# Kernel optimization log

Measured on AMD Instinct MI355X. Metric: run time of the kernel, lower is better.

The kernel has to match this reference:

```python
"""Hybrid decoder layer: parallel head groups (Hymba-style) mixing a causal LongNet-style
dilated sliding-window attention group with a chunked causal gMLP spatial-gating group,
sandwich RMSNorm, dense SwiGLU FFN, and Gemma-3n-style gated per-layer input embeddings.

Inputs:  x (BATCH, SEQ, D_MODEL) float32, p (DEPTH, BATCH, SEQ, PLE_DIM) float32, plus
         per-layer parameters stacked on a leading DEPTH axis.
Output:  (BATCH, SEQ, D_MODEL).
"""
import jax, jax.numpy as jnp
from jax import lax

D_MODEL = 1024
BATCH = 4
SEQ = 8192
DEPTH = 1

PLE_DIM = 256
MIX_WIDTH = D_MODEL
ATTN_WIDTH = MIX_WIDTH // 2
SGU_WIDTH = MIX_WIDTH - ATTN_WIDTH
HEAD_DIM = 64
N_ATTN_HEADS = ATTN_WIDTH // HEAD_DIM
N_SGU_GROUPS = 4
SGU_GROUP_DIM = SGU_WIDTH // N_SGU_GROUPS
SGU_CHUNK = 128
DILATION_PAIRS = ((128, 1), (512, 4), (2048, 16))
QBLK = 128
D_FF = ((8 * D_MODEL + 3 * 256 - 1) // (3 * 256)) * 256
PROJ_COLS = 3 * ATTN_WIDTH + 2 * SGU_WIDTH
EPS = 1e-6
NEG = -1e30


def rmsnorm(x, g):
    xf = x.astype(jnp.float32)
    y = xf * lax.rsqrt(jnp.mean(xf * xf, axis=-1, keepdims=True) + EPS)
    return (y * g.astype(jnp.float32)).astype(x.dtype)


def layernorm(x, g, b):
    xf = x.astype(jnp.float32)
    mu = jnp.mean(xf, axis=-1, keepdims=True)
    xc = xf - mu
    y = xc * lax.rsqrt(jnp.mean(xc * xc, axis=-1, keepdims=True) + EPS)
    return (y * g.astype(jnp.float32) + b.astype(jnp.float32)).astype(x.dtype)


def dilated_branch(q, k, v, slopes, window, dilation):
    """Causal dilated sliding window: query t attends to t - j*dilation, j = 0..window//dilation.
    q, k, v: (B, H, S, hd) float32. Returns out (B, H, S, hd), lse (B, H, S)."""
    B, H, S, hd = q.shape
    span = dilation * QBLK
    s_pad = -(-S // span) * span
    M = s_pad // dilation
    nb = M // QBLK
    n_steps = window // dilation
    pad = ((0, 0), (0, 0), (0, s_pad - S), (0, 0))

    def to_blocks(t):
        t = jnp.pad(t, pad).reshape(B, H, M, dilation, hd).transpose(0, 1, 3, 2, 4)
        return t.reshape(B, H, dilation, nb, QBLK, hd)

    def with_prev(t):
        prev = jnp.pad(t, ((0, 0), (0, 0), (0, 0), (1, 0), (0, 0), (0, 0)))[:, :, :, :-1]
        return jnp.concatenate([prev, t], axis=-2)

    qb = to_blocks(q)
    kc = with_prev(to_blocks(k))
    vc = with_prev(to_blocks(v))
    s = jnp.einsum('bhrnqc,bhrnkc->bhrnqk', qb, kc)

    qi = jnp.arange(QBLK)[:, None]
    ki = jnp.arange(2 * QBLK)[None, :]
    steps = QBLK + qi - ki
    blk = jnp.arange(nb)[:, None, None]
    valid = (steps >= 0) & (steps <= n_steps) & (blk * QBLK - QBLK + ki >= 0)
    dist = (jnp.clip(steps, 0, None) * dilation).astype(jnp.float32)
    bias = -slopes[:, None, None] * dist[None]
    s = s + bias[None, :, None, None]
    s = jnp.where(valid[None, None, None], s, NEG)
    mx = jnp.max(s, axis=-1, keepdims=True)
    e = jnp.exp(s - mx)
    den = jnp.sum(e, axis=-1)
    o = jnp.einsum('bhrnqk,bhrnkc->bhrnqc', e, vc) / den[..., None]
    lse = mx[..., 0] + jnp.log(den)
    o = o.reshape(B, H, dilation, M, hd).transpose(0, 1, 3, 2, 4).reshape(B, H, s_pad, hd)[:, :, :S]
    lse = lse.reshape(B, H, dilation, M).transpose(0, 1, 3, 2).reshape(B, H, s_pad)[:, :, :S]
    return o, lse


def dilated_attention(q, k, v):
    """q, k, v: (B, S, ATTN_WIDTH). Mixture of dilations merged by softmax denominators."""
    B, S, _ = q.shape
    dtype = q.dtype

    def heads(t):
        return t.reshape(B, S, N_ATTN_HEADS, HEAD_DIM).transpose(0, 2, 1, 3).astype(jnp.float32)

    qh = heads(q) * (HEAD_DIM ** -0.5)
    kh, vh = heads(k), heads(v)
    slopes = 2.0 ** (-8.0 * (jnp.arange(N_ATTN_HEADS, dtype=jnp.float32) + 1.0) / N_ATTN_HEADS)
    outs, lses = [], []
    for window, dilation in DILATION_PAIRS:
        o, l = dilated_branch(qh, kh, vh, slopes, window, dilation)
        outs.append(o)
        lses.append(l)
    w = jax.nn.softmax(jnp.stack(lses, axis=0), axis=0)
    out = jnp.sum(w[..., None] * jnp.stack(outs, axis=0), axis=0)
    return out.transpose(0, 2, 1, 3).reshape(B, S, ATTN_WIDTH).astype(dtype)


def spatial_gating(u, z, ln_g, ln_b, w_s, b_s):
    """Chunked causal gMLP spatial gating unit. u, z: (B, S, SGU_WIDTH)."""
    B, S, _ = u.shape
    nc = S // SGU_CHUNK
    u = jax.nn.gelu(u).reshape(B, S, N_SGU_GROUPS, SGU_GROUP_DIM)
    z = jax.nn.gelu(z).reshape(B, S, N_SGU_GROUPS, SGU_GROUP_DIM)
    z = layernorm(z, ln_g, ln_b)
    zc = z.reshape(B, nc, SGU_CHUNK, N_SGU_GROUPS, SGU_GROUP_DIM)
    causal = jnp.tril(jnp.ones((SGU_CHUNK, SGU_CHUNK), dtype=w_s.dtype))
    wm = w_s * causal[None]
    mixed = jnp.einsum('gij,bnjgc->bnigc', wm, zc) + b_s.T[None, None, :, :, None]
    out = u * mixed.reshape(B, S, N_SGU_GROUPS, SGU_GROUP_DIM)
    return out.reshape(B, S, SGU_WIDTH)


def setup_inputs(seed: int = 0) -> dict:
    key = jax.random.key(seed)
    ks = jax.random.split(key, 20)
    f32 = jnp.float32

    def nrm(k, shape, scale):
        return jax.random.normal(k, shape, f32) * scale

    def gain(k, shape):
        return 1.0 + 0.05 * jax.random.normal(k, shape, f32)

    L = DEPTH
    return {
        "x": jax.random.normal(ks[0], (BATCH, SEQ, D_MODEL), f32),
        "p": jax.random.normal(ks[1], (DEPTH, BATCH, SEQ, PLE_DIM), f32),
        "ln_pre_mix": gain(ks[2], (L, D_MODEL)),
        "w_in": nrm(ks[3], (L, D_MODEL, PROJ_COLS), D_MODEL ** -0.5),
        "sgu_ln_g": gain(ks[4], (L, SGU_GROUP_DIM)),
        "sgu_ln_b": nrm(ks[5], (L, SGU_GROUP_DIM), 0.02),
        "w_spatial": nrm(ks[6], (L, N_SGU_GROUPS, SGU_CHUNK, SGU_CHUNK), SGU_CHUNK ** -0.5),
        "b_spatial": gain(ks[7], (L, N_SGU_GROUPS, SGU_CHUNK)),
        "attn_out_norm": gain(ks[8], (L, ATTN_WIDTH)),
        "sgu_out_norm": gain(ks[9], (L, SGU_WIDTH)),
        "w_out": nrm(ks[10], (L, MIX_WIDTH, D_MODEL), MIX_WIDTH ** -0.5),
        "ln_post_mix": gain(ks[11], (L, D_MODEL)),
        "ln_pre_ffn": gain(ks[12], (L, D_MODEL)),
        "w_gate_up": nrm(ks[13], (L, D_MODEL, 2 * D_FF), D_MODEL ** -0.5),
        "w_down": nrm(ks[14], (L, D_FF, D_MODEL), D_FF ** -0.5),
        "ln_post_ffn": gain(ks[15], (L, D_MODEL)),
        "w_pe_gate": nrm(ks[16], (L, D_MODEL, D_MODEL), D_MODEL ** -0.5),
        "b_pe_gate": nrm(ks[17], (L, D_MODEL), 0.02),
        "w_pe_proj": nrm(ks[18], (L, PLE_DIM, D_MODEL), PLE_DIM ** -0.5),
    }


def reference(x, p, ln_pre_mix, w_in, sgu_ln_g, sgu_ln_b, w_spatial, b_spatial,
              attn_out_norm, sgu_out_norm, w_out, ln_post_mix, ln_pre_ffn, w_gate_up,
              w_down, ln_post_ffn, w_pe_gate, b_pe_gate, w_pe_proj):
    h = x
    splits = [ATTN_WIDTH, 2 * ATTN_WIDTH, 3 * ATTN_WIDTH, 3 * ATTN_WIDTH + SGU_WIDTH]
    for i in range(DEPTH):
        a = rmsnorm(h, ln_pre_mix[i])
        proj = a @ w_in[i]
        q, k, v, u, z = jnp.split(proj, splits, axis=-1)
        attn = dilated_attention(q, k, v)
        sgu = spatial_gating(u, z, sgu_ln_g[i], sgu_ln_b[i], w_spatial[i], b_spatial[i])
        groups = jnp.concatenate([rmsnorm(attn, attn_out_norm[i]),
                                  rmsnorm(sgu, sgu_out_norm[i])], axis=-1)
        mixed = groups @ w_out[i]
        h = h + rmsnorm(mixed, ln_post_mix[i])
        f = rmsnorm(h, ln_pre_ffn[i])
        g, up = jnp.split(f @ w_gate_up[i], 2, axis=-1)
        y = (jax.nn.silu(g) * up) @ w_down[i]
        h = h + rmsnorm(y, ln_post_ffn[i])
        gate = jax.nn.sigmoid(h @ w_pe_gate[i] + b_pe_gate[i])
        h = h + gate * (p[i] @ w_pe_proj[i])
    return h
```

## Files before the change

### kernel.hip

```cpp
#include <hip/hip_runtime.h>
#include <hip/hip_cooperative_groups.h>
#include <cstdio>
#include <cstdint>
namespace cg = cooperative_groups;
namespace pg8 {
#define PG8_LAS __attribute__((address_space(3)))
typedef unsigned short bf16_t;
typedef short bf16x8 __attribute__((ext_vector_type(8)));
typedef float f32x4 __attribute__((ext_vector_type(4)));
typedef unsigned u32x4 __attribute__((ext_vector_type(4)));
constexpr int BM = 256, BK = 64, HALF = 128, HTB = HALF * BK * 2  , STAGE_BYTES = 8 * HTB, NXCD = 8, WGM = 8;

__host__ __device__ __forceinline__ int lds_byte(int r, int c) { const int st = (r >> 4) * 2 + (c >> 5), rr = r & 15, cc = c & 31, ob = rr * 64 + cc * 2; return st * 1024 + (ob ^ (((ob >> 9) & 1) << 5)); }
__host__ __device__ __forceinline__ void stage_rc(int b, int& R, int& C) { const int st = b / 1024, sb = b % 1024, swz = sb ^ (((sb >> 9) & 1) << 5); R = (st >> 1) * 16 + swz / 64; C = (st & 1) * 32 + (swz % 64) / 2; }
__host__ __device__ __forceinline__ int perm32(int rho) { const int n = rho >> 4, i = rho & 15; return 8 * (i >> 2) + 4 * n + (i & 3); }

struct Unit { int pm, pn; };
struct Gemm { const bf16_t* A; const bf16_t* Bt; int M, N, K; };

struct StaticOrder {
    int nM, nN, nwg, G, c;
    __host__ __device__ void init(int M, int N, int G_, int c_) { nM = M / BM; nN = N / BM; nwg = nM * nN; G = G_; c = c_; }
    __host__ __device__ bool next(int i, Unit& u) const {
        const long L = (long)i * G + c; if (L >= nwg) return false;
        int wgid = (int)L; { const int q = nwg / NXCD, r = nwg % NXCD, xcd = wgid % NXCD, off = wgid / NXCD; wgid = (xcd < r ? xcd * (q + 1) : r * (q + 1) + (xcd - r) * q) + off; }
        const int nig = WGM * nN, gid = wgid / nig, fm = gid * WGM, gsz = (nM - fm) < WGM ? (nM - fm) : WGM;
        u.pm = fm + ((wgid % nig) % gsz); u.pn = (wgid % nig) / gsz; return true;
    }
    __device__ __forceinline__ void a_ready(const Unit&) const {}
    __device__ __forceinline__ void done(const Unit&) const {}
};

__device__ __forceinline__ unsigned cvt_pk_bf16(float lo, float hi) { unsigned r; asm volatile("v_cvt_pk_bf16_f32 %0, %1, %2" : "=v"(r) : "v"(lo), "v"(hi)); return r; }
typedef unsigned u32x2 __attribute__((ext_vector_type(2)));
__device__ __forceinline__ int lane_id_asm() { int l; asm volatile("v_mbcnt_lo_u32_b32 %0, -1, 0\n\tv_mbcnt_hi_u32_b32 %0, -1, %0" : "=v"(l)); return l; }
__device__ __forceinline__ float gelu_tanh(float x) {
    const float u = 0.7978845608028654f * (x + 0.044715f * x * x * x);
    const float e = __builtin_amdgcn_exp2f(-2.885390081777927f * u);
    return x * __builtin_amdgcn_rcpf(1.0f + e);
}
__device__ __forceinline__ float sigmoid_f(float x) { return __builtin_amdgcn_rcpf(1.0f + __builtin_amdgcn_exp2f(-1.4426950408889634f * x)); }

template <int MODE> struct EpiBf16M {
    static constexpr bool PERM = true, AFTER_DRAIN = false;
    bf16_t* O; int ldc;
    __device__ __forceinline__ void operator()(const f32x4 (&acc)[2][2][4][2], const Unit& u, int wr, int wc, int fr, int fq) const {
        const int row0 = u.pm * BM + wr * 64 + fr, col0 = u.pn * BM + wc * 32 + 8 * fq;
        const int mode = (MODE == 1) ? (u.pn < 2 ? 1 : (u.pn >= 6 ? 2 : 0)) : 0;
#pragma unroll
        for (int ai = 0; ai < 2; ++ai)
#pragma unroll
            for (int m = 0; m < 4; ++m) { bf16_t* rowp = O + (size_t)(row0 + ai * HALF + m * 16) * ldc + col0;
#pragma unroll
                for (int bj = 0; bj < 2; ++bj) { f32x4 v0 = acc[ai][bj][m][0], v1 = acc[ai][bj][m][1];
                    if (mode == 1) { v0 = v0 * 0.125f; v1 = v1 * 0.125f; }
                    else if (mode == 2) {
#pragma unroll
                        for (int e = 0; e < 4; ++e) { v0[e] = gelu_tanh(v0[e]); v1[e] = gelu_tanh(v1[e]); } }
                    u32x4 w; w.x = cvt_pk_bf16(v0[0], v0[1]); w.y = cvt_pk_bf16(v0[2], v0[3]); w.z = cvt_pk_bf16(v1[0], v1[1]); w.w = cvt_pk_bf16(v1[2], v1[3]);
                    *(u32x4*)(rowp + bj * HALF) = w; } }
    }
};
struct EpiSwiglu {
    static constexpr bool PERM = true, AFTER_DRAIN = false;
    bf16_t* O; int ldc;
    __device__ __forceinline__ void operator()(const f32x4 (&acc)[2][2][4][2], const Unit& u, int wr, int wc, int fr, int fq) const {
        const int row0 = u.pm * BM + wr * 64 + fr, col0 = u.pn * HALF + wc * 32 + 8 * fq;
#pragma unroll
        for (int ai = 0; ai < 2; ++ai)
#pragma unroll
            for (int m = 0; m < 4; ++m) { bf16_t* rowp = O + (size_t)(row0 + ai * HALF + m * 16) * ldc + col0;
                f32x4 r0, r1;
#pragma unroll
                for (int e = 0; e < 4; ++e) { const float g0 = acc[ai][0][m][0][e], g1 = acc[ai][0][m][1][e];
                    r0[e] = g0 * sigmoid_f(g0) * acc[ai][1][m][0][e]; r1[e] = g1 * sigmoid_f(g1) * acc[ai][1][m][1][e]; }
                u32x4 w; w.x = cvt_pk_bf16(r0[0], r0[1]); w.y = cvt_pk_bf16(r0[2], r0[3]); w.z = cvt_pk_bf16(r1[0], r1[1]); w.w = cvt_pk_bf16(r1[2], r1[3]);
                *(u32x4*)rowp = w; }
    }
};
struct EpiF32 {
    static constexpr bool PERM = false, AFTER_DRAIN = false;
    float* O; int ldc;
    __device__ __forceinline__ void operator()(const f32x4 (&acc)[2][2][4][2], const Unit& u, int wr, int wc, int fr, int fq) const {
        const int row0 = u.pm * BM + wr * 64 + fr, col0 = u.pn * BM + wc * 32 + 4 * fq;
#pragma unroll
        for (int ai = 0; ai < 2; ++ai)
#pragma unroll
            for (int m = 0; m < 4; ++m) { float* rowp = O + (size_t)(row0 + ai * HALF + m * 16) * ldc + col0;
#pragma unroll
                for (int bj = 0; bj < 2; ++bj)
#pragma unroll
                    for (int n = 0; n < 2; ++n) *(f32x4*)(rowp + bj * HALF + n * 16) = acc[ai][bj][m][n]; }
    }
};
struct EpiFinal {
    static constexpr bool PERM = false, AFTER_DRAIN = false;
    const float* H2; const bf16_t* PE; const float* bias; float* O; int ldc;
    __device__ __forceinline__ void operator()(const f32x4 (&acc)[2][2][4][2], const Unit& u, int wr, int wc, int fr, int fq) const {
        const int row0 = u.pm * BM + wr * 64 + fr, col0 = u.pn * BM + wc * 32 + 4 * fq;
        f32x4 bv[2][2];
#pragma unroll
        for (int bj = 0; bj < 2; ++bj)
#pragma unroll
            for (int n = 0; n < 2; ++n) bv[bj][n] = *(const f32x4*)(bias + col0 + bj * HALF + n * 16);
#pragma unroll
        for (int ai = 0; ai < 2; ++ai)
#pragma unroll
            for (int m = 0; m < 4; ++m) { const size_t off = (size_t)(row0 + ai * HALF + m * 16) * ldc + col0;
#pragma unroll
                for (int bj = 0; bj < 2; ++bj)
#pragma unroll
                    for (int n = 0; n < 2; ++n) { const size_t o2 = off + bj * HALF + n * 16;
                        const f32x4 h = *(const f32x4*)(H2 + o2); const u32x2 pw = *(const u32x2*)(PE + o2);
                        f32x4 pe; pe[0] = __uint_as_float(pw.x << 16); pe[1] = __uint_as_float(pw.x & 0xffff0000u); pe[2] = __uint_as_float(pw.y << 16); pe[3] = __uint_as_float(pw.y & 0xffff0000u);
                        const f32x4 a = acc[ai][bj][m][n] + bv[bj][n]; f32x4 o;
#pragma unroll
                        for (int e = 0; e < 4; ++e) o[e] = h[e] + sigmoid_f(a[e]) * pe[e];
                        *(f32x4*)(O + o2) = o; } }
    }
};

template <class Epi, class Sched, bool ALIGN_EPI = false, bool SP2 = false>
__device__ __forceinline__ void gemm_phase(PG8_LAS unsigned char* lds, const Gemm g, const Sched& S, const Epi& E, const int wave_id) {
    const int wid = wave_id, lane = lane_id_asm(), tid = wid * 64 + lane, wr = wid >> 2, wc = wid & 3, fr = lane & 15, fq = lane >> 4;
    const int K = g.K, nt = K / BK;
    unsigned voffA[2], voffB[2];
#pragma unroll
    for (int i = 0; i < 2; ++i) { int R, C; stage_rc(tid * 16 + i * 8192, R, C); const int Rb = Epi::PERM ? ((R & ~31) + perm32(R & 31)) : R;
        voffA[i] = (unsigned)(R * K + C) * 2u; voffB[i] = (unsigned)(Rb * K + C) * 2u; }
    const size_t kstep = (size_t)(BK * 2);
    const size_t hstep = (size_t)HALF * K * 2;
    const size_t tstep = 2 * hstep;
    const unsigned ldsw = (unsigned)wid * 1024u;
    const int aoff = lds_byte(wr * 64 + fr, fq * 8), boff = lds_byte(wc * 32 + fr, fq * 8);
#define PG8_SA(b, h) (((b) * 2 + (h)) * HTB)
#define PG8_SB(b, h) ((4 + (b) * 2 + (h)) * HTB)
#define PG8_STAGE(bufoff, gbase, voff) do { _Pragma("unroll") for (int _i = 0; _i < 2; ++_i) \
        __builtin_amdgcn_global_load_lds((const unsigned*)((const char*)(gbase) + (voff)[_i]), (PG8_LAS unsigned*)(lds + (bufoff) + ldsw + _i * 8192), 16, 0, 0); } while (0)
#define PG8_LDA(dst, b, h) do { _Pragma("unroll") for (int m = 0; m < 4; ++m) _Pragma("unroll") for (int k = 0; k < 2; ++k) dst[m][k] = *(const PG8_LAS bf16x8*)(lds + PG8_SA(b, h) + aoff + m * 2048 + k * 1024); } while (0)
#define PG8_LDB(dst, b, h) do { _Pragma("unroll") for (int n = 0; n < 2; ++n) _Pragma("unroll") for (int k = 0; k < 2; ++k) dst[n][k] = *(const PG8_LAS bf16x8*)(lds + PG8_SB(b, h) + boff + n * 2048 + k * 1024); } while (0)
#define PG8_MMA(ai, bj, At, Bt) do { __builtin_amdgcn_s_setprio(1); _Pragma("unroll") for (int m = 0; m < 4; ++m) _Pragma("unroll") for (int n = 0; n < 2; ++n) _Pragma("unroll") for (int k = 0; k < 2; ++k) \
        acc[ai][bj][m][n] = __builtin_amdgcn_mfma_f32_16x16x32_bf16(Bt[n][k], At[m][k], acc[ai][bj][m][n], 0, 0, 0); __builtin_amdgcn_s_setprio(0); } while (0)
#define PG8_WAIT_V(n) asm volatile("s_waitcnt vmcnt(" #n ")" ::: "memory")
#define PG8_WAIT_L(n) asm volatile("s_waitcnt lgkmcnt(" #n ")" ::: "memory")
#define PG8_BAR __builtin_amdgcn_s_barrier()
#define PG8_SCHED __builtin_amdgcn_sched_barrier(0)
// ... 87 lines not shown
#undef PG8_MMA
#undef PG8_WAIT_V
#undef PG8_WAIT_L
#undef PG8_BAR
#undef PG8_SCHED
}
}

constexpr int NWAVES = 8;
constexpr int BATCH = 4, SEQ = 8192, DM = 1024, MTOK = BATCH * SEQ, PLE = 256, AW = 512, SW = 512, HD = 64, NH = 8, NG = 4, GD = 128, CHUNK = 128, DFF = 2816, PC = 2560;
constexpr float EPS = 1e-6f;
#ifndef MK_N_LAUNCHES
#define MK_N_LAUNCHES 1
#endif
constexpr int N_PHASES = 10;

constexpr size_t MiB = 1u << 20;
constexpr size_t WS_W1 = 2 * MiB, WS_W2 = 8 * MiB, WS_W3 = 10 * MiB, WS_W4 = 22 * MiB, WS_W5 = 28 * MiB, WS_W6 = 30 * MiB;
constexpr size_t WS_XN = 32 * MiB;
constexpr size_t WS_PE = 96 * MiB;
constexpr size_t WS_PB = 160 * MiB;
constexpr size_t WS_PROJ = 176 * MiB;
constexpr size_t WS_AO = 336 * MiB;
constexpr size_t WS_LSE = 432 * MiB;
constexpr size_t WS_SG = 436 * MiB;
constexpr size_t WS_GROUPS = 176 * MiB;
constexpr size_t WS_MIXED = 240 * MiB;
constexpr size_t WS_H1 = 368 * MiB;
constexpr size_t WS_ACT = 176 * MiB;
constexpr size_t WS_END = 496 * MiB;
static_assert(WS_ACT + (size_t)MTOK * DFF * 2 <= WS_H1 && WS_MIXED + (size_t)MTOK * DM * 4 <= WS_H1 && WS_H1 + (size_t)MTOK * DM * 4 <= WS_END, "ws map");
static_assert(WS_PROJ + (size_t)MTOK * PC * 2 <= WS_AO && WS_AO + 3 * (size_t)MTOK * AW * 2 <= WS_LSE && WS_SG + (size_t)MTOK * SW * 2 <= WS_END, "ws map 2");

constexpr int RING_BYTES = 131072;
constexpr int LDS_BYTES = 147456;

#define GAS __attribute__((address_space(1)))
#define LAS __attribute__((address_space(3)))
typedef unsigned short bf16;
typedef unsigned v4u __attribute__((ext_vector_type(4)));
typedef unsigned v2u __attribute__((ext_vector_type(2)));
typedef float f32x4 __attribute__((ext_vector_type(4)));
typedef short bf16x8 __attribute__((ext_vector_type(8)));
typedef short v4i16_t __attribute__((ext_vector_type(4)));
typedef float f32x2_t __attribute__((ext_vector_type(2)));
typedef __bf16 bf16x2_t __attribute__((ext_vector_type(2)));
#define LDS_WAIT() asm volatile("s_waitcnt lgkmcnt(0)" ::: "memory")
__device__ __forceinline__ unsigned pk2(float lo, float hi) { f32x2_t v = {lo, hi}; bf16x2_t b = __builtin_convertvector(v, bf16x2_t); return __builtin_bit_cast(unsigned, b); }
__device__ __forceinline__ float bflo(unsigned w) { return __uint_as_float(w << 16); }
__device__ __forceinline__ float bfhi(unsigned w) { return __uint_as_float(w & 0xffff0000u); }
__device__ __forceinline__ float wave_sum(float v) {
#pragma unroll
    for (int o = 1; o < 64; o <<= 1) v += __shfl_xor(v, o);
    return v;
}
__device__ __forceinline__ v4i16_t tr_read(LAS unsigned char* p) { return __builtin_amdgcn_ds_read_tr16_b64_v4i16((LAS v4i16_t*)p); }

struct Args { const float* in[19]; float* out; unsigned char* ws; int ph_lo, ph_hi; };
#define CAS __attribute__((address_space(4)))
__device__ __forceinline__ const float* arg_in(int i) {
    const CAS unsigned char* kp = (const CAS unsigned char*)__builtin_amdgcn_kernarg_segment_ptr();
    asm volatile("" : "+s"(kp));
    typedef const float* cfp_t;
    return *(const CAS cfp_t*)(kp + 8 * i);
}
struct Frame {
// ... 5 lines not shown
__device__ __forceinline__ void p0_transpose_item(const float* W, int K, int N, bf16* WT, int mode, const float* ks0, const float* ks1, LAS float* scr, int item, int lane) {
    const int nblk = N / 32, kb = item / nblk, nb = item % nblk, k0 = 64 * kb, n0 = 32 * nb;
#pragma unroll 8
    for (int i = 0; i < 32; ++i) { const int kk = 2 * i + (lane >> 5); const int kg = k0 + kk;
        const float sc = ks0 ? (kg < 512 ? ks0[kg] : ks1[kg - 512]) : 1.0f;
        scr[kk * 33 + (lane & 31)] = W[(size_t)kg * N + n0 + (lane & 31)] * sc; }
    LDS_WAIT(); asm volatile("" ::: "memory");
    int d0 = n0;
    if (mode == 1) { d0 = (n0 < DFF) ? ((n0 / 128) * 256 + (n0 % 128)) : (((n0 - DFF) / 128) * 256 + 128 + ((n0 - DFF) % 128)); }
    const int c = lane & 7;
#pragma unroll
    for (int j = 0; j < 4; ++j) { const int n = (lane >> 3) + 8 * j; const LAS float* s = scr + (8 * c) * 33 + n;
        v4u o; o.x = pk2(s[0 * 33], s[1 * 33]); o.y = pk2(s[2 * 33], s[3 * 33]); o.z = pk2(s[4 * 33], s[5 * 33]); o.w = pk2(s[6 * 33], s[7 * 33]);
        *(GAS v4u*)(WT + (size_t)(d0 + n) * K + k0 + 8 * c) = o; }
    LDS_WAIT(); asm volatile("" ::: "memory");
}
__device__ __forceinline__ void p0_prologue(Frame& F, const Args& A) {
    const int lane_ = pg8::lane_id_asm();
    LAS float* scr = (LAS float*)(F.lds + F.wave * 16384);
    const int gw = F.vcu * NWAVES + F.wave, NGW = F.G * NWAVES;
    bf16* W1t = (bf16*)(F.ws + WS_W1); bf16* W2t = (bf16*)(F.ws + WS_W2); bf16* W3t = (bf16*)(F.ws + WS_W3);
    bf16* W4t = (bf16*)(F.ws + WS_W4); bf16* W5t = (bf16*)(F.ws + WS_W5); bf16* W6t = (bf16*)(F.ws + WS_W6);
    constexpr int I1 = (DM / 64) * (PC / 32), I2 = (DM / 64) * (DM / 32), I3 = (DM / 64) * (2 * DFF / 32), I4 = (DFF / 64) * (DM / 32), I5 = I2, I6 = (PLE / 64) * (DM / 32);
    constexpr int NITEMS = I1 + I2 + I3 + I4 + I5 + I6;
    for (int it = gw; it < NITEMS; it += NGW) {
        int r = it;
        if (r < I1) { p0_transpose_item(arg_in(3), DM, PC, W1t, 0, arg_in(2), arg_in(2) + 512, scr, r, lane_); continue; } r -= I1;
        if (r < I2) { p0_transpose_item(arg_in(10), DM, DM, W2t, 0, arg_in(8), arg_in(9), scr, r, lane_); continue; } r -= I2;
        if (r < I3) { p0_transpose_item(arg_in(13), DM, 2 * DFF, W3t, 1, arg_in(12), arg_in(12) + 512, scr, r, lane_); continue; } r -= I3;
        if (r < I4) { p0_transpose_item(arg_in(14), DFF, DM, W4t, 0, nullptr, nullptr, scr, r, lane_); continue; } r -= I4;
        if (r < I5) { p0_transpose_item(arg_in(16), DM, DM, W5t, 0, nullptr, nullptr, scr, r, lane_); continue; } r -= I5;
        p0_transpose_item(arg_in(18), PLE, DM, W6t, 0, nullptr, nullptr, scr, r, lane_);
    }
    bf16* XN = (bf16*)(F.ws + WS_XN); bf16* PB = (bf16*)(F.ws + WS_PB);
    for (int m = gw; m < MTOK; m += NGW) {
        const GAS f32x4* xr = (const GAS f32x4*)(arg_in(0) + (size_t)m * DM) + lane_;
        f32x4 v[4]; float s = 0.f;
#pragma unroll
        for (int j = 0; j < 4; ++j) { v[j] = xr[64 * j]; s += (v[j].x * v[j].x + v[j].y * v[j].y) + (v[j].z * v[j].z + v[j].w * v[j].w); }
        const f32x4 pv = *((const GAS f32x4*)(arg_in(1) + (size_t)m * PLE) + lane_);
        const float rinv = 1.0f / sqrtf(wave_sum(s) * (1.0f / DM) + EPS);
        GAS v2u* o8 = (GAS v2u*)(XN + (size_t)m * DM) + lane_;
#pragma unroll
        for (int j = 0; j < 4; ++j) { v2u o; o.x = pk2(v[j].x * rinv, v[j].y * rinv); o.y = pk2(v[j].z * rinv, v[j].w * rinv); o8[64 * j] = o; }
        v2u po; po.x = pk2(pv.x, pv.y); po.y = pk2(pv.z, pv.w);
        *((GAS v2u*)(PB + (size_t)m * PLE) + lane_) = po;
    }
}

constexpr int KP = 144;
constexpr int ATT_LDS_K = 0, ATT_LDS_V = 256 * KP;
constexpr int ATT_ITEMS = 3 * BATCH * NH * 64;
struct AttItem { int br, b, h, d, tok_cur, tok_prev; bool first; };
__device__ __forceinline__ AttItem att_decode(int id) {
    AttItem I; I.br = id / 2048; int rem = id % 2048; I.b = rem / 512; rem %= 512; I.h = rem / 64; const int s = rem % 64;
    I.d = 1 << (2 * I.br); const int nb = 64 >> (2 * I.br); const int r = s / nb, n = s % nb;
    I.first = (n == 0);
    I.tok_cur = I.b * SEQ + r + I.d * (128 * n); I.tok_prev = I.first ? I.tok_cur : I.tok_cur - I.d * 128;
    return I;
}
__device__ __forceinline__ void att_load(const AttItem& I, const bf16* PROJ, int tid, v4u (&kr)[4], v4u (&vr)[4]) {
#pragma unroll
    for (int i = 0; i < 4; ++i) { const int c = tid + 512 * i, row = c >> 3, ch = c & 7;
        const int tok = (row < 128) ? (I.tok_prev + I.d * row) : (I.tok_cur + I.d * (row - 128));
        const bf16* src = PROJ + (size_t)tok * PC + AW + I.h * HD + ch * 8;
        kr[i] = *(const GAS v4u*)src; vr[i] = *(const GAS v4u*)(src + AW); }
}
__device__ __forceinline__ void att_phase(Frame& F, const Args& A, int first_item, int n_items) {
    const bf16* PROJ = (const bf16*)(F.ws + WS_PROJ);
    bf16* AO = (bf16*)(F.ws + WS_AO); float* LSE = (float*)(F.ws + WS_LSE);
    LAS unsigned char* lds = F.lds;
    const int lane = pg8::lane_id_asm(), w = F.wave, tid = w * 64 + lane, l15 = lane & 15, fq = lane >> 4;
    v4u kr[4], vr[4];
    AttItem I = att_decode(first_item);
    att_load(I, PROJ, tid, kr, vr);
    for (int it = 0; it < n_items; ++it) {
#pragma unroll
        for (int i = 0; i < 4; ++i) { const int c = tid + 512 * i, row = c >> 3, ch = c & 7;
            *(LAS v4u*)(lds + ATT_LDS_K + row * KP + ch * 16) = kr[i]; *(LAS v4u*)(lds + ATT_LDS_V + row * KP + ch * 16) = vr[i]; }
        const AttItem C = I;
        __syncthreads();
        if (it + 1 < n_items) { I = att_decode(first_item + it + 1); att_load(I, PROJ, tid, kr, vr); }
        const int qtok = C.tok_cur + C.d * (16 * w + l15);
        const bf16* qp = PROJ + (size_t)qtok * PC + C.h * HD + 8 * fq;
        const bf16x8 q0 = *(const GAS bf16x8*)qp, q1 = *(const GAS bf16x8*)(qp + 32);
        f32x4 s[9];
#pragma unroll
        for (int kk = 0; kk < 9; ++kk) {
            LAS unsigned char* kp = lds + ATT_LDS_K + (16 * (w + kk) + l15) * KP + 16 * fq;
            const bf16x8 a0 = *(const LAS bf16x8*)kp, a1 = *(const LAS bf16x8*)(kp + 64);
            f32x4 z = {0.f, 0.f, 0.f, 0.f};
            z = __builtin_amdgcn_mfma_f32_16x16x32_bf16(a0, q0, z, 0, 0, 0);
            s[kk] = __builtin_amdgcn_mfma_f32_16x16x32_bf16(a1, q1, z, 0, 0, 0);
        }
        const float LOG2E = 1.4426950408889634f;
        const float c2 = LOG2E * (float)C.d * __builtin_amdgcn_exp2f(-(float)(C.h + 1));
        float mx = -3.0e38f;
#pragma unroll
        for (int kk = 0; kk < 9; ++kk)
#pragma unroll
            for (int j = 0; j < 4; ++j) { const int steps = 128 - 16 * kk + l15 - 4 * fq - j;
                const bool valid = (steps >= 0) && (steps <= 128) && (!C.first || (16 * (w + kk) + 4 * fq + j >= 128));
                const float v = valid ? (s[kk][j] * LOG2E - c2 * (float)steps) : -3.0e38f;
                s[kk][j] = v; mx = fmaxf(mx, v); }
        mx = fmaxf(mx, __shfl_xor(mx, 16)); mx = fmaxf(mx, __shfl_xor(mx, 32));
        float sum = 0.f;
#pragma unroll
        for (int kk = 0; kk < 9; ++kk)
#pragma unroll
            for (int j = 0; j < 4; ++j) { const float p = __builtin_amdgcn_exp2f(s[kk][j] - mx); s[kk][j] = p; sum += p; }
        sum += __shfl_xor(sum, 16); sum += __shfl_xor(sum, 32);
        f32x4 o[4];
#pragma unroll
        for (int d0 = 0; d0 < 4; ++d0) o[d0] = (f32x4){0.f, 0.f, 0.f, 0.f};
#pragma unroll
        for (int pp = 0; pp < 5; ++pp) {
            const int kA = 2 * pp, kB = (pp < 4) ? 2 * pp + 1 : 2 * pp;
            v4u pw; pw.x = pk2(s[kA][0], s[kA][1]); pw.y = pk2(s[kA][2], s[kA][3]);
            if (pp < 4) { pw.z = pk2(s[kB][0], s[kB][1]); pw.w = pk2(s[kB][2], s[kB][3]); } else { pw.z = 0u; pw.w = 0u; }
            const bf16x8 pf = __builtin_bit_cast(bf16x8, pw);
            LAS unsigned char* va = lds + ATT_LDS_V + (16 * (w + kA) + 4 * fq + (l15 >> 2)) * KP + 8 * (l15 & 3);
            LAS unsigned char* vb = lds + ATT_LDS_V + (16 * (w + kB) + 4 * fq + (l15 >> 2)) * KP + 8 * (l15 & 3);
#pragma unroll
            for (int d0 = 0; d0 < 4; ++d0) {
                const v4i16_t lo = tr_read(va + 32 * d0), hi = tr_read(vb + 32 * d0);
                const bf16x8 vf = {lo[0], lo[1], lo[2], lo[3], hi[0], hi[1], hi[2], hi[3]};
                o[d0] = __builtin_amdgcn_mfma_f32_16x16x32_bf16(vf, pf, o[d0], 0, 0, 0);
            }
        }
        const float inv = 1.0f / sum;
        bf16* op = AO + (size_t)C.br * MTOK * AW + (size_t)qtok * AW + C.h * HD + 4 * fq;
#pragma unroll
        for (int d0 = 0; d0 < 4; ++d0) { v2u ow; ow.x = pk2(o[d0][0] * inv, o[d0][1] * inv); ow.y = pk2(o[d0][2] * inv, o[d0][3] * inv); *(GAS v2u*)(op + 16 * d0) = ow; }
        if (fq == 0) LSE[(size_t)C.br * MTOK * NH + (size_t)qtok * NH + C.h] = mx + __builtin_amdgcn_logf(sum);
        __syncthreads();
    }
}
// ... 119 lines not shown
#pragma unroll
        for (int j = 0; j < 4; ++j) { v[j] = yr[64 * j]; hv[j] = hr[64 * j]; s += (v[j].x * v[j].x + v[j].y * v[j].y) + (v[j].z * v[j].z + v[j].w * v[j].w); }
        const float r1 = 1.0f / sqrtf(wave_sum(s) * (1.0f / DM) + EPS);
        GAS v2u* o8 = (GAS v2u*)(HB + (size_t)m * DM) + lane;
#pragma unroll
        for (int j = 0; j < 4; ++j) { v[j] = hv[j] + v[j] * r1 * gv[j]; hr[64 * j] = v[j]; v2u o; o.x = pk2(v[j].x, v[j].y); o.y = pk2(v[j].z, v[j].w); o8[64 * j] = o; }
    }
}

__device__ __forceinline__ void grid_bar(unsigned* ctr, unsigned target, int wave) {
    asm volatile("s_waitcnt vmcnt(0)" ::: "memory");
    __syncthreads();
    if (wave == 0) {
        if (pg8::lane_id_asm() == 0) {
            __builtin_amdgcn_fence(__ATOMIC_RELEASE, "agent");
            asm volatile("s_waitcnt vmcnt(0)" ::: "memory");
            __hip_atomic_fetch_add(ctr, 1u, __ATOMIC_RELAXED, __HIP_MEMORY_SCOPE_AGENT);
            while (__hip_atomic_load(ctr, __ATOMIC_RELAXED, __HIP_MEMORY_SCOPE_AGENT) < target) __builtin_amdgcn_s_sleep(2);
            __builtin_amdgcn_fence(__ATOMIC_ACQUIRE, "agent");
            asm volatile("s_waitcnt vmcnt(0)" ::: "memory");
        }
    }
    __syncthreads();
}

__global__ void __launch_bounds__(NWAVES * 64, 2) mk_fwd(Args args) {
    extern __shared__ __attribute__((aligned(16))) unsigned char lds_raw[];
    cg::grid_group grid = cg::this_grid();
    Frame F;
    F.lds = (LAS unsigned char*)lds_raw;
    F.wave = __builtin_amdgcn_readfirstlane(threadIdx.x >> 6);
    F.G = gridDim.x; { const int bx = blockIdx.x; F.vcu = (F.G % 8 == 0) ? (bx % 8) * (F.G / 8) + bx / 8 : bx; }
    F.out = args.out; F.ws = args.ws;
    const int lo = args.ph_lo, hi = args.ph_hi;
#define IN(k) (lo <= (k) && (k) < hi)
    unsigned* const bar_ctr = (unsigned*)F.ws;
#define SEAM(k) do { if (IN(k) && IN((k) + 1)) { if ((k) == 0) grid.sync(); else grid_bar(bar_ctr, (unsigned)F.G * (unsigned)(k), F.wave); } } while (0)
    const pg8::bf16_t* XN = (const pg8::bf16_t*)(F.ws + WS_XN);

    if (IN(0)) { if (blockIdx.x == 0 && threadIdx.x == 0) __hip_atomic_store(bar_ctr, 0u, __ATOMIC_RELAXED, __HIP_MEMORY_SCOPE_AGENT); p0_prologue(F, args); }
    SEAM(0);
    if (IN(1)) {
        { pg8::Gemm g{XN, (const pg8::bf16_t*)(F.ws + WS_W1), MTOK, PC, DM}; pg8::StaticOrder S; S.init(MTOK, PC, F.G, (int)blockIdx.x);
          pg8::EpiBf16M<1> E{(pg8::bf16_t*)(F.ws + WS_PROJ), PC};
          pg8::gemm_phase<pg8::EpiBf16M<1>, pg8::StaticOrder, true, true>(F.lds, g, S, E, F.wave); }
        { pg8::Gemm g{(const pg8::bf16_t*)(F.ws + WS_PB), (const pg8::bf16_t*)(F.ws + WS_W6), MTOK, DM, PLE}; pg8::StaticOrder S; S.init(MTOK, DM, F.G, (int)blockIdx.x);
          pg8::EpiBf16M<0> E{(pg8::bf16_t*)(F.ws + WS_PE), DM};
          pg8::gemm_phase<pg8::EpiBf16M<0>, pg8::StaticOrder, true, true>(F.lds, g, S, E, F.wave); }
    }
    SEAM(1);
    if (IN(2)) {
        { const int per = (ATT_ITEMS + F.G - 1) / F.G; const int f0 = F.vcu * per; int n = ATT_ITEMS - f0; n = n < 0 ? 0 : (n > per ? per : n); if (n > 0) att_phase(F, args, f0, n); }
        __syncthreads();
        { const int per = (SGU_ITEMS + F.G - 1) / F.G; const int f0 = F.vcu * per; int n = SGU_ITEMS - f0; n = n < 0 ? 0 : (n > per ? per : n); if (n > 0) sgu_phase(F, args, f0, n); }
    }
    SEAM(2);
    if (IN(3)) { merge_phase(F, args); }
    SEAM(3);
    if (IN(4)) {
        pg8::Gemm g{(const pg8::bf16_t*)(F.ws + WS_GROUPS), (const pg8::bf16_t*)(F.ws + WS_W2), MTOK, DM, DM}; pg8::StaticOrder S; S.init(MTOK, DM, F.G, (int)blockIdx.x);
        pg8::EpiF32 E{(float*)(F.ws + WS_MIXED), DM};
        pg8::gemm_phase<pg8::EpiF32, pg8::StaticOrder, true, true>(F.lds, g, S, E, F.wave);
    }
    SEAM(4);
    if (IN(5)) { rowpass_mix(F, args); }
    SEAM(5);
    if (IN(6)) {
        pg8::Gemm g{XN, (const pg8::bf16_t*)(F.ws + WS_W3), MTOK, 2 * DFF, DM}; pg8::StaticOrder S; S.init(MTOK, 2 * DFF, F.G, (int)blockIdx.x);
        pg8::EpiSwiglu E{(pg8::bf16_t*)(F.ws + WS_ACT), DFF};
        pg8::gemm_phase<pg8::EpiSwiglu, pg8::StaticOrder, true, true>(F.lds, g, S, E, F.wave);
    }
    SEAM(6);
    if (IN(7)) {
        pg8::Gemm g{(const pg8::bf16_t*)(F.ws + WS_ACT), (const pg8::bf16_t*)(F.ws + WS_W4), MTOK, DM, DFF}; pg8::StaticOrder S; S.init(MTOK, DM, F.G, (int)blockIdx.x);
        pg8::EpiF32 E{F.out, DM};
        pg8::gemm_phase<pg8::EpiF32, pg8::StaticOrder, true, true>(F.lds, g, S, E, F.wave);
    }
    SEAM(7);
    if (IN(8)) { rowpass_ffn(F, args); }
    SEAM(8);
    if (IN(9)) {
        pg8::Gemm g{XN, (const pg8::bf16_t*)(F.ws + WS_W5), MTOK, DM, DM}; pg8::StaticOrder S; S.init(MTOK, DM, F.G, (int)blockIdx.x);
        pg8::EpiFinal E{(const float*)(F.ws + WS_H1), (const pg8::bf16_t*)(F.ws + WS_PE), arg_in(17), F.out, DM};
        pg8::gemm_phase<pg8::EpiFinal, pg8::StaticOrder, true, true>(F.lds, g, S, E, F.wave);
    }
#undef IN
#undef SEAM
}

extern "C" void kernel_launch(void* const* d_in, const int* in_sizes, int n_in, void* d_out, int out_size, void* d_ws, size_t ws_size, hipStream_t stream) {
    static int grid = 0;
    if (grid == 0) {
        if (n_in != 19 || in_sizes[0] != MTOK * DM || out_size != MTOK * DM || ws_size < WS_END) { fprintf(stderr, "kernel_launch: unexpected shapes (n_in %d, in0 %d, out %d, ws %zu); nothing launched\n", n_in, n_in > 0 ? in_sizes[0] : -1, out_size, ws_size); grid = -1; return; }
        int dev = 0, cus = 0, per_cu = 0;
        if (hipGetDevice(&dev) != hipSuccess || hipDeviceGetAttribute(&cus, hipDeviceAttributeMultiprocessorCount, dev) != hipSuccess) { grid = -1; return; }
        if (hipFuncSetAttribute((const void*)mk_fwd, hipFuncAttributeMaxDynamicSharedMemorySize, LDS_BYTES) != hipSuccess) { fprintf(stderr, "kernel_launch: hipFuncSetAttribute failed\n"); grid = -1; return; }
        if (hipOccupancyMaxActiveBlocksPerMultiprocessor(&per_cu, (const void*)mk_fwd, NWAVES * 64, LDS_BYTES) != hipSuccess || per_cu < 1) { fprintf(stderr, "kernel_launch: occupancy query says %d\n", per_cu); per_cu = 1; }
        (void)hipGetLastError();
        grid = cus;
    }
    if (grid < 0) return;
    Args a{};
    for (int i = 0; i < 19; ++i) a.in[i] = (const float*)d_in[i];
    a.out = (float*)d_out; a.ws = (unsigned char*)d_ws;
    if (MK_N_LAUNCHES == 1) {
        a.ph_lo = 0; a.ph_hi = N_PHASES;
        void* params[] = {&a};
        hipError_t e = hipLaunchCooperativeKernel((const void*)mk_fwd, dim3(grid), dim3(NWAVES * 64), params, LDS_BYTES, stream);
        if (e != hipSuccess) fprintf(stderr, "kernel_launch: cooperative launch failed: %s (grid %d)\n", hipGetErrorString(e), grid);
    } else {
        for (int ph = 0; ph < N_PHASES; ++ph) {
            a.ph_lo = ph; a.ph_hi = ph + 1;
            hipLaunchKernelGGL(mk_fwd, dim3(grid), dim3(NWAVES * 64), LDS_BYTES, stream, a);
        }
    }
}
```

Before: 1.489 ms.

## Fold RMSNorm row passes into GEMM epilogues with atomic row sum-of-squares

Removes the two separate row-pass phases (rowpass_mix, rowpass_ffn) and their grid barriers. The residual-add and post-norm now happen inside the out-projection and down-projection GEMM epilogues, which accumulate per-row sum-of-squares atomically and spin on a per-row-block counter until all column tiles have contributed. The pre-norm scale is deferred into the next GEMM's epilogue instead of being applied when XN is written, and the residual stream is kept in bf16 instead of fp32. Also simplifies the attention mask computation. The cost is in-epilogue spin-waits that depend on all tiles of a row block being co-resident, plus extra bf16 rounding of the residual.

```diff
diff --git a/kernel.hip b/kernel.hip
--- a/kernel.hip
+++ b/kernel.hip
@@ -43,17 +43,20 @@
 
 template <int MODE> struct EpiBf16M {
     static constexpr bool PERM = true, AFTER_DRAIN = false;
-    bf16_t* O; int ldc;
+    bf16_t* O; int ldc; const float* ss;
     __device__ __forceinline__ void operator()(const f32x4 (&acc)[2][2][4][2], const Unit& u, int wr, int wc, int fr, int fq) const {
         const int row0 = u.pm * BM + wr * 64 + fr, col0 = u.pn * BM + wc * 32 + 8 * fq;
         const int mode = (MODE == 1) ? (u.pn < 2 ? 1 : (u.pn >= 6 ? 2 : 0)) : 0;
 #pragma unroll
         for (int ai = 0; ai < 2; ++ai)
 #pragma unroll
-            for (int m = 0; m < 4; ++m) { bf16_t* rowp = O + (size_t)(row0 + ai * HALF + m * 16) * ldc + col0;
+            for (int m = 0; m < 4; ++m) { const int row = row0 + ai * HALF + m * 16; bf16_t* rowp = O + (size_t)row * ldc + col0;
+                float rs = 1.0f;
+                if (MODE == 1) { rs = 1.0f / sqrtf(ss[row] * (1.0f / 1024.0f) + 1e-6f); if (mode == 1) rs *= 0.125f; }
 #pragma unroll
                 for (int bj = 0; bj < 2; ++bj) { f32x4 v0 = acc[ai][bj][m][0], v1 = acc[ai][bj][m][1];
-                    if (mode == 1) { v0 = v0 * 0.125f; v1 = v1 * 0.125f; }
+                    if (MODE == 1) { v0 = v0 * rs; v1 = v1 * rs; }
+                    if (false) { }
                     else if (mode == 2) {
 #pragma unroll
                         for (int e = 0; e < 4; ++e) { v0[e] = gelu_tanh(v0[e]); v1[e] = gelu_tanh(v1[e]); } }
@@ -63,19 +66,76 @@
 };
 struct EpiSwiglu {
     static constexpr bool PERM = true, AFTER_DRAIN = false;
-    bf16_t* O; int ldc;
+    bf16_t* O; int ldc; const float* ss;
     __device__ __forceinline__ void operator()(const f32x4 (&acc)[2][2][4][2], const Unit& u, int wr, int wc, int fr, int fq) const {
         const int row0 = u.pm * BM + wr * 64 + fr, col0 = u.pn * HALF + wc * 32 + 8 * fq;
 #pragma unroll
         for (int ai = 0; ai < 2; ++ai)
 #pragma unroll
-            for (int m = 0; m < 4; ++m) { bf16_t* rowp = O + (size_t)(row0 + ai * HALF + m * 16) * ldc + col0;
+            for (int m = 0; m < 4; ++m) { const int row = row0 + ai * HALF + m * 16; bf16_t* rowp = O + (size_t)row * ldc + col0;
+                const float r2 = 1.0f / sqrtf(ss[row] * (1.0f / 1024.0f) + 1e-6f);
                 f32x4 r0, r1;
 #pragma unroll
-                for (int e = 0; e < 4; ++e) { const float g0 = acc[ai][0][m][0][e], g1 = acc[ai][0][m][1][e];
-                    r0[e] = g0 * sigmoid_f(g0) * acc[ai][1][m][0][e]; r1[e] = g1 * sigmoid_f(g1) * acc[ai][1][m][1][e]; }
+                for (int e = 0; e < 4; ++e) { const float g0 = acc[ai][0][m][0][e] * r2, g1 = acc[ai][0][m][1][e] * r2;
+                    r0[e] = g0 * sigmoid_f(g0) * (acc[ai][1][m][0][e] * r2); r1[e] = g1 * sigmoid_f(g1) * (acc[ai][1][m][1][e] * r2); }
                 u32x4 w; w.x = cvt_pk_bf16(r0[0], r0[1]); w.y = cvt_pk_bf16(r0[2], r0[3]); w.z = cvt_pk_bf16(r1[0], r1[1]); w.w = cvt_pk_bf16(r1[2], r1[3]);
                 *(u32x4*)rowp = w; }
+    }
+};
+template <bool SS2> struct EpiResNorm {
+    static constexpr bool PERM = false, AFTER_DRAIN = false;
+    bf16_t* HB; const float* gain; float* ss1; unsigned* cnt; float* ss2; int ldc;
+    __device__ __forceinline__ void operator()(f32x4 (&acc)[2][2][4][2], const Unit& u, int wr, int wc, int fr, int fq) const {
+        const int row0 = u.pm * BM + wr * 64 + fr, col0 = u.pn * BM + wc * 32 + 4 * fq;
+        u32x2 pre[4][2][2];
+#pragma unroll
+        for (int m = 0; m < 4; ++m)
+#pragma unroll
+            for (int bj = 0; bj < 2; ++bj)
+#pragma unroll
+                for (int n = 0; n < 2; ++n) pre[m][bj][n] = *(const u32x2*)(HB + (size_t)(row0 + m * 16) * ldc + col0 + bj * HALF + n * 16);
+#pragma unroll
+        for (int ai = 0; ai < 2; ++ai)
+#pragma unroll
+            for (int m = 0; m < 4; ++m) { float q = 0.f;
+#pragma unroll
+                for (int bj = 0; bj < 2; ++bj)
+#pragma unroll
+                    for (int n = 0; n < 2; ++n) { const f32x4 x = acc[ai][bj][m][n]; q += (x[0] * x[0] + x[1] * x[1]) + (x[2] * x[2] + x[3] * x[3]); }
+                q += __shfl_xor(q, 16); q += __shfl_xor(q, 32);
+                if (fq == 0) unsafeAtomicAdd(ss1 + row0 + ai * HALF + m * 16, q); }
+        asm volatile("s_waitcnt vmcnt(0)" ::: "memory");
+        unsigned* c = cnt + 64 * u.pm;
+        if (fr == 0 && fq == 0) __hip_atomic_fetch_add(c, 1u, __ATOMIC_RELAXED, __HIP_MEMORY_SCOPE_AGENT);
+        f32x4 gv[2][2];
+#pragma unroll
+        for (int bj = 0; bj < 2; ++bj)
+#pragma unroll
+            for (int n = 0; n < 2; ++n) gv[bj][n] = *(const f32x4*)(gain + col0 + bj * HALF + n * 16);
+        while (__hip_atomic_load(c, __ATOMIC_RELAXED, __HIP_MEMORY_SCOPE_AGENT) < 32u) __builtin_amdgcn_s_sleep(1);
+        __builtin_amdgcn_fence(__ATOMIC_ACQUIRE, "agent");
+        float r1[2][4];
+#pragma unroll
+        for (int ai = 0; ai < 2; ++ai)
+#pragma unroll
+            for (int m = 0; m < 4; ++m) r1[ai][m] = __hip_atomic_load(ss1 + row0 + ai * HALF + m * 16, __ATOMIC_RELAXED, __HIP_MEMORY_SCOPE_AGENT);
+#pragma unroll
+        for (int ai = 0; ai < 2; ++ai)
+#pragma unroll
+            for (int m = 0; m < 4; ++m) { const int row = row0 + ai * HALF + m * 16; const size_t off = (size_t)row * ldc + col0;
+                const float rr = 1.0f / sqrtf(r1[ai][m] * (1.0f / 1024.0f) + 1e-6f);
+                float q2 = 0.f;
+#pragma unroll
+                for (int bj = 0; bj < 2; ++bj)
+#pragma unroll
+                    for (int n = 0; n < 2; ++n) { const size_t o2 = off + bj * HALF + n * 16;
+                        const u32x2 pw = (ai == 0) ? pre[m][bj][n] : *(const u32x2*)(HB + o2);
+                        f32x4 b; b[0] = __uint_as_float(pw.x << 16); b[1] = __uint_as_float(pw.x & 0xffff0000u); b[2] = __uint_as_float(pw.y << 16); b[3] = __uint_as_float(pw.y & 0xffff0000u);
+                        const f32x4 h = b + acc[ai][bj][m][n] * rr * gv[bj][n];
+                        u32x2 w; w.x = cvt_pk_bf16(h[0], h[1]); w.y = cvt_pk_bf16(h[2], h[3]); *(u32x2*)(HB + o2) = w;
+                        if (SS2) q2 += (h[0] * h[0] + h[1] * h[1]) + (h[2] * h[2] + h[3] * h[3]); }
+                if (SS2) { q2 += __shfl_xor(q2, 16); q2 += __shfl_xor(q2, 32); if (fq == 0) unsafeAtomicAdd(ss2 + row, q2); }
+                if (m & 1) asm volatile("" ::: "memory"); }
     }
 };
 struct EpiF32 {
@@ -95,7 +155,7 @@
 };
 struct EpiFinal {
     static constexpr bool PERM = false, AFTER_DRAIN = false;
-    const float* H2; const bf16_t* PE; const float* bias; float* O; int ldc;
+    const bf16_t* H2; const bf16_t* PE; const float* bias; float* O; int ldc;
     __device__ __forceinline__ void operator()(const f32x4 (&acc)[2][2][4][2], const Unit& u, int wr, int wc, int fr, int fq) const {
         const int row0 = u.pm * BM + wr * 64 + fr, col0 = u.pn * BM + wc * 32 + 4 * fq;
         f32x4 bv[2][2];
@@ -111,7 +171,8 @@
                 for (int bj = 0; bj < 2; ++bj)
 #pragma unroll
                     for (int n = 0; n < 2; ++n) { const size_t o2 = off + bj * HALF + n * 16;
-                        const f32x4 h = *(const f32x4*)(H2 + o2); const u32x2 pw = *(const u32x2*)(PE + o2);
+                        const u32x2 hw = *(const u32x2*)(H2 + o2); const u32x2 pw = *(const u32x2*)(PE + o2);
+                        f32x4 h; h[0] = __uint_as_float(hw.x << 16); h[1] = __uint_as_float(hw.x & 0xffff0000u); h[2] = __uint_as_float(hw.y << 16); h[3] = __uint_as_float(hw.y & 0xffff0000u);
                         f32x4 pe; pe[0] = __uint_as_float(pw.x << 16); pe[1] = __uint_as_float(pw.x & 0xffff0000u); pe[2] = __uint_as_float(pw.y << 16); pe[3] = __uint_as_float(pw.y & 0xffff0000u);
                         const f32x4 a = acc[ai][bj][m][n] + bv[bj][n]; f32x4 o;
 #pragma unroll
@@ -265,6 +326,8 @@
 static_assert(WS_ACT + (size_t)MTOK * DFF * 2 <= WS_H1 && WS_MIXED + (size_t)MTOK * DM * 4 <= WS_H1 && WS_H1 + (size_t)MTOK * DM * 4 <= WS_END, "ws map");
 static_assert(WS_PROJ + (size_t)MTOK * PC * 2 <= WS_AO && WS_AO + 3 * (size_t)MTOK * AW * 2 <= WS_LSE && WS_SG + (size_t)MTOK * SW * 2 <= WS_END, "ws map 2");
 
+constexpr size_t CT_ZERO_LO = 4096, CT_SS1 = 4096, CT_SS2 = CT_SS1 + 131072, CT_SS3 = CT_SS2 + 131072, CT_CNT1 = 524288, CT_CNT3 = CT_CNT1 + 32768, CT_ZERO_HI = CT_CNT3 + 32768, CT_SS0 = 1048576;
+static_assert(CT_SS3 + 131072 <= CT_CNT1 && CT_ZERO_HI <= 2 * MiB && (MTOK / 256) * 256 <= 32768, "control map");
 constexpr int RING_BYTES = 131072;
 constexpr int LDS_BYTES = 147456;
 
@@ -336,6 +399,8 @@
         if (r < I5) { p0_transpose_item(arg_in(16), DM, DM, W5t, 0, nullptr, nullptr, scr, r, lane_); continue; } r -= I5;
         p0_transpose_item(arg_in(18), PLE, DM, W6t, 0, nullptr, nullptr, scr, r, lane_);
     }
+    { const v4u z = {0u, 0u, 0u, 0u}; GAS v4u* zp = (GAS v4u*)(F.ws + CT_ZERO_LO);
+      for (int i = gw * 64 + lane_; i < (int)((CT_ZERO_HI - CT_ZERO_LO) / 16); i += NGW * 64) zp[i] = z; }
     bf16* XN = (bf16*)(F.ws + WS_XN); bf16* PB = (bf16*)(F.ws + WS_PB);
     for (int m = gw; m < MTOK; m += NGW) {
         const GAS f32x4* xr = (const GAS f32x4*)(arg_in(0) + (size_t)m * DM) + lane_;
@@ -343,10 +408,11 @@
 #pragma unroll
         for (int j = 0; j < 4; ++j) { v[j] = xr[64 * j]; s += (v[j].x * v[j].x + v[j].y * v[j].y) + (v[j].z * v[j].z + v[j].w * v[j].w); }
         const f32x4 pv = *((const GAS f32x4*)(arg_in(1) + (size_t)m * PLE) + lane_);
-        const float rinv = 1.0f / sqrtf(wave_sum(s) * (1.0f / DM) + EPS);
+        const float ssum = wave_sum(s);
+        if (lane_ == 0) ((float*)(F.ws + CT_SS0))[m] = ssum;
         GAS v2u* o8 = (GAS v2u*)(XN + (size_t)m * DM) + lane_;
 #pragma unroll
-        for (int j = 0; j < 4; ++j) { v2u o; o.x = pk2(v[j].x * rinv, v[j].y * rinv); o.y = pk2(v[j].z * rinv, v[j].w * rinv); o8[64 * j] = o; }
+        for (int j = 0; j < 4; ++j) { v2u o; o.x = pk2(v[j].x, v[j].y); o.y = pk2(v[j].z, v[j].w); o8[64 * j] = o; }
         v2u po; po.x = pk2(pv.x, pv.y); po.y = pk2(pv.z, pv.w);
         *((GAS v2u*)(PB + (size_t)m * PLE) + lane_) = po;
     }
@@ -397,16 +463,21 @@
             z = __builtin_amdgcn_mfma_f32_16x16x32_bf16(a0, q0, z, 0, 0, 0);
             s[kk] = __builtin_amdgcn_mfma_f32_16x16x32_bf16(a1, q1, z, 0, 0, 0);
         }
-        const float LOG2E = 1.4426950408889634f;
+        const float LOG2E = 1.4426950408889634f, NEGBIG = -3.0e38f;
         const float c2 = LOG2E * (float)C.d * __builtin_amdgcn_exp2f(-(float)(C.h + 1));
-        float mx = -3.0e38f;
-#pragma unroll
-        for (int kk = 0; kk < 9; ++kk)
-#pragma unroll
-            for (int j = 0; j < 4; ++j) { const int steps = 128 - 16 * kk + l15 - 4 * fq - j;
-                const bool valid = (steps >= 0) && (steps <= 128) && (!C.first || (16 * (w + kk) + 4 * fq + j >= 128));
-                const float v = valid ? (s[kk][j] * LOG2E - c2 * (float)steps) : -3.0e38f;
+        const int t = l15 - 4 * fq; const float ft = (float)t;
+        float mx = NEGBIG;
+#pragma unroll
+        for (int kk = 0; kk < 9; ++kk) {
+            const bool blk_dead = C.first && (w + kk < 8);
+#pragma unroll
+            for (int j = 0; j < 4; ++j) {
+                float v = s[kk][j] * LOG2E - c2 * ((float)(128 - 16 * kk - j) + ft);
+                if (kk == 0) v = (t > j) ? NEGBIG : v;
+                if (kk == 8) v = (t < j) ? NEGBIG : v;
+                v = blk_dead ? NEGBIG : v;
                 s[kk][j] = v; mx = fmaxf(mx, v); }
+        }
         mx = fmaxf(mx, __shfl_xor(mx, 16)); mx = fmaxf(mx, __shfl_xor(mx, 32));
         float sum = 0.f;
 #pragma unroll
@@ -592,59 +663,57 @@
     F.wave = __builtin_amdgcn_readfirstlane(threadIdx.x >> 6);
     F.G = gridDim.x; { const int bx = blockIdx.x; F.vcu = (F.G % 8 == 0) ? (bx % 8) * (F.G / 8) + bx / 8 : bx; }
     F.out = args.out; F.ws = args.ws;
-    const int lo = args.ph_lo, hi = args.ph_hi;
-#define IN(k) (lo <= (k) && (k) < hi)
+#ifndef REPEAT_MASK
+#define REPEAT_MASK 0
+#endif
+#define REPS(k) ((((REPEAT_MASK) >> (k)) & 1) ? 2 : 1)
     unsigned* const bar_ctr = (unsigned*)F.ws;
-#define SEAM(k) do { if (IN(k) && IN((k) + 1)) { if ((k) == 0) grid.sync(); else grid_bar(bar_ctr, (unsigned)F.G * (unsigned)(k), F.wave); } } while (0)
+    unsigned epoch = 0;
+#define SEAM() do { ++epoch; if (epoch == 1) grid.sync(); else grid_bar(bar_ctr, (unsigned)F.G * (epoch - 1), F.wave); } while (0)
     const pg8::bf16_t* XN = (const pg8::bf16_t*)(F.ws + WS_XN);
 
-    if (IN(0)) { if (blockIdx.x == 0 && threadIdx.x == 0) __hip_atomic_store(bar_ctr, 0u, __ATOMIC_RELAXED, __HIP_MEMORY_SCOPE_AGENT); p0_prologue(F, args); }
-    SEAM(0);
-    if (IN(1)) {
+    for (int rep_ = 0; rep_ < REPS(0); ++rep_) { if (blockIdx.x == 0 && threadIdx.x == 0) __hip_atomic_store(bar_ctr, 0u, __ATOMIC_RELAXED, __HIP_MEMORY_SCOPE_AGENT); p0_prologue(F, args); }
+    SEAM();
+    for (int rep_ = 0; rep_ < REPS(1); ++rep_) {
         { pg8::Gemm g{XN, (const pg8::bf16_t*)(F.ws + WS_W1), MTOK, PC, DM}; pg8::StaticOrder S; S.init(MTOK, PC, F.G, (int)blockIdx.x);
-          pg8::EpiBf16M<1> E{(pg8::bf16_t*)(F.ws + WS_PROJ), PC};
+          pg8::EpiBf16M<1> E{(pg8::bf16_t*)(F.ws + WS_PROJ), PC, (const float*)(F.ws + CT_SS0)};
           pg8::gemm_phase<pg8::EpiBf16M<1>, pg8::StaticOrder, true, true>(F.lds, g, S, E, F.wave); }
         { pg8::Gemm g{(const pg8::bf16_t*)(F.ws + WS_PB), (const pg8::bf16_t*)(F.ws + WS_W6), MTOK, DM, PLE}; pg8::StaticOrder S; S.init(MTOK, DM, F.G, (int)blockIdx.x);
-          pg8::EpiBf16M<0> E{(pg8::bf16_t*)(F.ws + WS_PE), DM};
+          pg8::EpiBf16M<0> E{(pg8::bf16_t*)(F.ws + WS_PE), DM, nullptr};
           pg8::gemm_phase<pg8::EpiBf16M<0>, pg8::StaticOrder, true, true>(F.lds, g, S, E, F.wave); }
     }
-    SEAM(1);
-    if (IN(2)) {
+    SEAM();
+    for (int rep_ = 0; rep_ < REPS(2); ++rep_) {
         { const int per = (ATT_ITEMS + F.G - 1) / F.G; const int f0 = F.vcu * per; int n = ATT_ITEMS - f0; n = n < 0 ? 0 : (n > per ? per : n); if (n > 0) att_phase(F, args, f0, n); }
         __syncthreads();
         { const int per = (SGU_ITEMS + F.G - 1) / F.G; const int f0 = F.vcu * per; int n = SGU_ITEMS - f0; n = n < 0 ? 0 : (n > per ? per : n); if (n > 0) sgu_phase(F, args, f0, n); }
     }
-    SEAM(2);
-    if (IN(3)) { merge_phase(F, args); }
-    SEAM(3);
-    if (IN(4)) {
+    SEAM();
+    for (int rep_ = 0; rep_ < REPS(3); ++rep_) { merge_phase(F, args); }
+    SEAM();
+    {
         pg8::Gemm g{(const pg8::bf16_t*)(F.ws + WS_GROUPS), (const pg8::bf16_t*)(F.ws + WS_W2), MTOK, DM, DM}; pg8::StaticOrder S; S.init(MTOK, DM, F.G, (int)blockIdx.x);
-        pg8::EpiF32 E{(float*)(F.ws + WS_MIXED), DM};
-        pg8::gemm_phase<pg8::EpiF32, pg8::StaticOrder, true, true>(F.lds, g, S, E, F.wave);
-    }
-    SEAM(4);
-    if (IN(5)) { rowpass_mix(F, args); }
-    SEAM(5);
-    if (IN(6)) {
+        pg8::EpiResNorm<true> E{(pg8::bf16_t*)(F.ws + WS_XN), arg_in(11), (float*)(F.ws + CT_SS1), (unsigned*)(F.ws + CT_CNT1), (float*)(F.ws + CT_SS2), DM};
+        pg8::gemm_phase<pg8::EpiResNorm<true>, pg8::StaticOrder, true, true>(F.lds, g, S, E, F.wave);
+    }
+    SEAM();
+    for (int rep_ = 0; rep_ < REPS(6); ++rep_) {
         pg8::Gemm g{XN, (const pg8::bf16_t*)(F.ws + WS_W3), MTOK, 2 * DFF, DM}; pg8::StaticOrder S; S.init(MTOK, 2 * DFF, F.G, (int)blockIdx.x);
-        pg8::EpiSwiglu E{(pg8::bf16_t*)(F.ws + WS_ACT), DFF};
+        pg8::EpiSwiglu E{(pg8::bf16_t*)(F.ws + WS_ACT), DFF, (const float*)(F.ws + CT_SS2)};
         pg8::gemm_phase<pg8::EpiSwiglu, pg8::StaticOrder, true, true>(F.lds, g, S, E, F.wave);
     }
-    SEAM(6);
-    if (IN(7)) {
+    SEAM();
+    {
         pg8::Gemm g{(const pg8::bf16_t*)(F.ws + WS_ACT), (const pg8::bf16_t*)(F.ws + WS_W4), MTOK, DM, DFF}; pg8::StaticOrder S; S.init(MTOK, DM, F.G, (int)blockIdx.x);
-        pg8::EpiF32 E{F.out, DM};
-        pg8::gemm_phase<pg8::EpiF32, pg8::StaticOrder, true, true>(F.lds, g, S, E, F.wave);
-    }
-    SEAM(7);
-    if (IN(8)) { rowpass_ffn(F, args); }
-    SEAM(8);
-    if (IN(9)) {
+        pg8::EpiResNorm<false> E{(pg8::bf16_t*)(F.ws + WS_XN), arg_in(15), (float*)(F.ws + CT_SS3), (unsigned*)(F.ws + CT_CNT3), nullptr, DM};
+        pg8::gemm_phase<pg8::EpiResNorm<false>, pg8::StaticOrder, true, true>(F.lds, g, S, E, F.wave);
+    }
+    SEAM();
+    for (int rep_ = 0; rep_ < REPS(9); ++rep_) {
         pg8::Gemm g{XN, (const pg8::bf16_t*)(F.ws + WS_W5), MTOK, DM, DM}; pg8::StaticOrder S; S.init(MTOK, DM, F.G, (int)blockIdx.x);
-        pg8::EpiFinal E{(const float*)(F.ws + WS_H1), (const pg8::bf16_t*)(F.ws + WS_PE), arg_in(17), F.out, DM};
+        pg8::EpiFinal E{XN, (const pg8::bf16_t*)(F.ws + WS_PE), arg_in(17), F.out, DM};
         pg8::gemm_phase<pg8::EpiFinal, pg8::StaticOrder, true, true>(F.lds, g, S, E, F.wave);
     }
-#undef IN
 #undef SEAM
 }
 
@@ -663,15 +732,8 @@
     Args a{};
     for (int i = 0; i < 19; ++i) a.in[i] = (const float*)d_in[i];
     a.out = (float*)d_out; a.ws = (unsigned char*)d_ws;
-    if (MK_N_LAUNCHES == 1) {
-        a.ph_lo = 0; a.ph_hi = N_PHASES;
-        void* params[] = {&a};
-        hipError_t e = hipLaunchCooperativeKernel((const void*)mk_fwd, dim3(grid), dim3(NWAVES * 64), params, LDS_BYTES, stream);
-        if (e != hipSuccess) fprintf(stderr, "kernel_launch: cooperative launch failed: %s (grid %d)\n", hipGetErrorString(e), grid);
-    } else {
-        for (int ph = 0; ph < N_PHASES; ++ph) {
-            a.ph_lo = ph; a.ph_hi = ph + 1;
-            hipLaunchKernelGGL(mk_fwd, dim3(grid), dim3(NWAVES * 64), LDS_BYTES, stream, a);
-        }
-    }
-}
+    a.ph_lo = 0; a.ph_hi = N_PHASES;
+    void* params[] = {&a};
+    hipError_t e = hipLaunchCooperativeKernel((const void*)mk_fwd, dim3(grid), dim3(NWAVES * 64), params, LDS_BYTES, stream);
+    if (e != hipSuccess) fprintf(stderr, "kernel_launch: cooperative launch failed: %s (grid %d)\n", hipGetErrorString(e), grid);
+}
```

New measurement: 1.386 ms. 1.07x faster.
